# Kernel optimization log

Hardware: AMD Instinct MI355X
Metric: run time of the kernel (lower is better)

The kernel has to match this reference:

```python
"""Bidirectional hybrid encoder trunk: DEPTH parallel-head-group layers plus a final RMSNorm.

Each layer: h = RMSNorm(x); one combined input projection of h is split into three head groups
(differential attention with rotary, bidirectional order-2 Hyena, 4-head cross-attention into memory).
Every group output is multiplied by its own SiLU gate path, the groups are concatenated and sent
through one output projection, and the result is added to the residual stream.

Inputs:  x (BATCH, SEQ, D_MODEL), mem (BATCH, MEM_LEN, D_MODEL), per-layer parameters stacked on a
leading DEPTH axis.  Output: (BATCH, SEQ, D_MODEL).
"""
import math
import jax, jax.numpy as jnp
from jax import lax

D_MODEL = 1024
BATCH = 2
SEQ = 8192
DEPTH = 2

MEM_LEN = 256
GROUP_W = 512
D_MIX = 3 * GROUP_W
DA_HEADS = 4
DA_QK_DIM = GROUP_W // (2 * DA_HEADS)
DA_V_DIM = 2 * DA_QK_DIM
HY_CH = GROUP_W
HY_ORDER = 2
SHORT_K = 3
HF_EMB = 33
HF_BANDS = (HF_EMB - 1) // 2
HF_ORDER = 64
HF_OUT = HY_ORDER * 2 * HY_CH
HF_TARGET = 1e-2
HF_FAST = 0.3
HF_SLOW = 1.5
HF_GAIN = 0.03
MEM_HEADS = 4
MEM_HEAD_DIM = GROUP_W // MEM_HEADS
D_IN = 10 * GROUP_W
ROPE_THETA = 10000.0
Q_BLOCK = 128
EPS = 1e-6


def rms_norm(x, g):
    x32 = x.astype(jnp.float32)
    y = x32 * lax.rsqrt(jnp.mean(x32 * x32, axis=-1, keepdims=True) + EPS)
    return (y * g.astype(jnp.float32)).astype(x.dtype)


def rope_tables(seq_len, dim):
    pos = jnp.arange(seq_len, dtype=jnp.float32)
    inv_freq = ROPE_THETA ** (-jnp.arange(0, dim, 2, dtype=jnp.float32) / dim)
    ang = pos[:, None] * inv_freq[None, :]
    return jnp.cos(ang)[:, None, None, :], jnp.sin(ang)[:, None, None, :]


def apply_rope(x, cos, sin):
    x32 = x.astype(jnp.float32)
    x1, x2 = jnp.split(x32, 2, axis=-1)
    return jnp.concatenate([x1 * cos - x2 * sin, x2 * cos + x1 * sin], axis=-1).astype(x.dtype)


def diff_attention(q, k, v, lam):
    """q,k: (B,S,H,2,dk); v: (B,S,H,dv); bidirectional, swept over 128-query blocks."""
    b, s, h, _, dk = q.shape
    dv = v.shape[-1]
    scale = dk ** -0.5
    kh = k.transpose(0, 2, 1, 3, 4)
    vh = v.transpose(0, 2, 1, 3)
    nb = s // Q_BLOCK
    qb = q.transpose(0, 2, 1, 3, 4).reshape(b, h, nb, Q_BLOCK, 2, dk).transpose(2, 0, 1, 3, 4, 5)

    def block(q_blk):
        scores = jnp.einsum('bhqtd,bhktd->tbhqk', q_blk, kh).astype(jnp.float32) * scale
        p = jax.nn.softmax(scores, axis=-1)
        a = p[0] - lam * p[1]
        return jnp.einsum('bhqk,bhkv->bhqv', a.astype(vh.dtype), vh)

    o = lax.map(block, qb)
    return o.transpose(1, 0, 3, 2, 4).reshape(b, s, h, dv)


def short_conv(u, w, bias):
    c = u.shape[-1]
    y = lax.conv_general_dilated(
        u, w[:, None, :].astype(u.dtype), window_strides=(1,),
        padding=((SHORT_K // 2, SHORT_K // 2),),
        dimension_numbers=('NWC', 'WIO', 'NWC'), feature_group_count=c)
    return y + bias.astype(u.dtype)


def hyena_filters(seq_len, w1, b1, w2, b2, w3, b3, w4, freq):
    """Implicit filters over positions 0..L-1 -> (L, ORDER, 2 directions, C), float32."""
    t = jnp.linspace(0.0, 1.0, seq_len, dtype=jnp.float32)[:, None]
    w = 2.0 * math.pi * jnp.arange(seq_len, dtype=jnp.float32)[:, None] / seq_len
    f = jnp.linspace(1e-4, HF_BANDS - 1, HF_BANDS, dtype=jnp.float32)[None, :]
    z = jnp.concatenate([t, jnp.cos(f * w), -jnp.sin(f * w)], axis=-1)
    fr = freq.astype(jnp.float32)
    hdn = jnp.sin(fr * (z @ w1.astype(jnp.float32) + b1.astype(jnp.float32)))
    hdn = jnp.sin(fr * (hdn @ w2.astype(jnp.float32) + b2.astype(jnp.float32)))
    hdn = jnp.sin(fr * (hdn @ w3.astype(jnp.float32) + b3.astype(jnp.float32)))
    filt = (hdn @ w4.astype(jnp.float32)).reshape(seq_len, HY_ORDER, 2, HY_CH)
    max_decay = math.log(HF_TARGET) / HF_FAST
    min_decay = math.log(HF_TARGET) / HF_SLOW
    deltas = jnp.abs(jnp.linspace(min_decay, max_decay, HY_CH, dtype=jnp.float32))
    decay = jnp.stack([jnp.exp(-t * deltas), jnp.exp(-t * deltas[::-1])], axis=1)
    return filt * decay[:, None, :, :]


def bidir_fft_conv(u, h_fwd, h_bwd, d_skip):
    """y[n] = sum_t h_fwd[t] u[n-t] + sum_t h_bwd[t] u[n+t+1] + d*u[n]; FFT with zero padding to 2L.
    u: (B,L,C); h_fwd, h_bwd: (L,C); d_skip: (C,)."""
    seq_len, c = u.shape[1], u.shape[2]
    n_fft = 2 * seq_len
    kc = jnp.concatenate([h_fwd, jnp.zeros((1, c), jnp.float32), h_bwd[:seq_len - 1][::-1]], axis=0)
    k_f = jnp.fft.rfft(kc, n=n_fft, axis=0)
    u32 = u.astype(jnp.float32)
    u_f = jnp.fft.rfft(u32, n=n_fft, axis=1)
    y = jnp.fft.irfft(u_f * k_f[None], n=n_fft, axis=1)[:, :seq_len]
    return (y + u32 * d_skip.astype(jnp.float32)).astype(u.dtype)


def hybrid_layer(x, mem, layer_idx, cos, sin, g_norm, w_in, lq1, lk1, lq2, lk2, g_sub,
                 conv_w, conv_b, hf_w1, hf_b1, hf_w2, hf_b2, hf_w3, hf_b3, hf_w4, hf_freq,
                 hy_skip, g_mem, w_mem_kv, w_out):
    b, s, _ = x.shape
    h = rms_norm(x, g_norm)
    proj = h @ w_in
    gw = GROUP_W
    da_q, da_k, da_v, da_g, hy_u, hy_g, m_q, m_g = jnp.split(
        proj, [gw, 2 * gw, 3 * gw, 4 * gw, 7 * gw, 8 * gw, 9 * gw], axis=-1)

    q = apply_rope(da_q.reshape(b, s, DA_HEADS, 2, DA_QK_DIM), cos, sin)
    k = apply_rope(da_k.reshape(b, s, DA_HEADS, 2, DA_QK_DIM), cos, sin)
    v = da_v.reshape(b, s, DA_HEADS, DA_V_DIM)
    lam_init = 0.8 - 0.6 * math.exp(-0.3 * layer_idx)
    lam = (jnp.exp(jnp.sum(lq1.astype(jnp.float32) * lk1.astype(jnp.float32)))
           - jnp.exp(jnp.sum(lq2.astype(jnp.float32) * lk2.astype(jnp.float32))) + lam_init)
    o = diff_attention(q, k, v, lam)
    o = rms_norm(o, g_sub) * (1.0 - lam_init)
    y_a = o.reshape(b, s, gw) * jax.nn.silu(da_g)

    u = short_conv(hy_u, conv_w, conv_b)
    z, x1, x2 = jnp.split(u, 3, axis=-1)
    filt = hyena_filters(s, hf_w1, hf_b1, hf_w2, hf_b2, hf_w3, hf_b3, hf_w4, hf_freq)
    z = x1 * bidir_fft_conv(z, filt[:, 0, 0], filt[:, 0, 1], hy_skip[0])
    z = x2 * bidir_fft_conv(z, filt[:, 1, 0], filt[:, 1, 1], hy_skip[1])
    y_b = z * jax.nn.silu(hy_g)

    m = rms_norm(mem, g_mem)
    m_k, m_v = jnp.split(m @ w_mem_kv, 2, axis=-1)
    m_k = m_k.reshape(b, MEM_LEN, MEM_HEADS, MEM_HEAD_DIM)
    m_v = m_v.reshape(b, MEM_LEN, MEM_HEADS, MEM_HEAD_DIM)
    qm = m_q.reshape(b, s, MEM_HEADS, MEM_HEAD_DIM)
    sc = jnp.einsum('bshd,bmhd->bhsm', qm, m_k).astype(jnp.float32) * (MEM_HEAD_DIM ** -0.5)
    pm = jax.nn.softmax(sc, axis=-1)
    om = jnp.einsum('bhsm,bmhd->bshd', pm.astype(m_v.dtype), m_v).reshape(b, s, gw)
    y_c = om * jax.nn.silu(m_g)

    y = jnp.concatenate([y_a, y_b, y_c], axis=-1) @ w_out
    return x + y


def setup_inputs(seed: int = 0) -> dict:
    key = jax.random.key(seed)
    ks = jax.random.split(key, 26)
    f32 = jnp.float32

    def nrm(k, shape, scale):
        return jax.random.normal(k, shape, f32) * scale

    return {
        "x": nrm(ks[0], (BATCH, SEQ, D_MODEL), 1.0),
        "mem": nrm(ks[1], (BATCH, MEM_LEN, D_MODEL), 1.0),
        "g_norm": 1.0 + nrm(ks[2], (DEPTH, D_MODEL), 0.01),
        "w_in": nrm(ks[3], (DEPTH, D_MODEL, D_IN), D_MODEL ** -0.5),
        "da_lam_q1": nrm(ks[4], (DEPTH, DA_QK_DIM), 0.1),
        "da_lam_k1": nrm(ks[5], (DEPTH, DA_QK_DIM), 0.1),
        "da_lam_q2": nrm(ks[6], (DEPTH, DA_QK_DIM), 0.1),
        "da_lam_k2": nrm(ks[7], (DEPTH, DA_QK_DIM), 0.1),
        "da_subln_g": 1.0 + nrm(ks[8], (DEPTH, DA_V_DIM), 0.01),
        "hy_conv_w": nrm(ks[9], (DEPTH, SHORT_K, 3 * HY_CH), SHORT_K ** -0.5),
        "hy_conv_b": nrm(ks[10], (DEPTH, 3 * HY_CH), 0.02),
        "hf_w1": nrm(ks[11], (DEPTH, HF_EMB, HF_ORDER), HF_EMB ** -0.5),
        "hf_b1": nrm(ks[12], (DEPTH, HF_ORDER), 0.02),
        "hf_w2": nrm(ks[13], (DEPTH, HF_ORDER, HF_ORDER), HF_ORDER ** -0.5),
        "hf_b2": nrm(ks[14], (DEPTH, HF_ORDER), 0.02),
        "hf_w3": nrm(ks[15], (DEPTH, HF_ORDER, HF_ORDER), HF_ORDER ** -0.5),
        "hf_b3": nrm(ks[16], (DEPTH, HF_ORDER), 0.02),
        "hf_w4": nrm(ks[17], (DEPTH, HF_ORDER, HF_OUT), HF_GAIN * HF_ORDER ** -0.5),
        "hf_freq": 1.0 + nrm(ks[18], (DEPTH, HF_ORDER), 0.01),
        "hy_skip": nrm(ks[19], (DEPTH, HY_ORDER, HY_CH), 0.1),
        "g_mem": 1.0 + nrm(ks[20], (DEPTH, D_MODEL), 0.01),
        "w_mem_kv": nrm(ks[21], (DEPTH, D_MODEL, 2 * GROUP_W), D_MODEL ** -0.5),
        "w_out": nrm(ks[22], (DEPTH, D_MIX, D_MODEL), D_MIX ** -0.5),
        "g_final": 1.0 + nrm(ks[23], (D_MODEL,), 0.01),
    }


def reference(x, mem, g_norm, w_in, da_lam_q1, da_lam_k1, da_lam_q2, da_lam_k2, da_subln_g,
              hy_conv_w, hy_conv_b, hf_w1, hf_b1, hf_w2, hf_b2, hf_w3, hf_b3, hf_w4, hf_freq,
              hy_skip, g_mem, w_mem_kv, w_out, g_final):
    cos, sin = rope_tables(x.shape[1], DA_QK_DIM)
    for l in range(DEPTH):
        x = hybrid_layer(
            x, mem, l, cos, sin, g_norm[l], w_in[l],
            da_lam_q1[l], da_lam_k1[l], da_lam_q2[l], da_lam_k2[l], da_subln_g[l],
            hy_conv_w[l], hy_conv_b[l], hf_w1[l], hf_b1[l], hf_w2[l], hf_b2[l],
            hf_w3[l], hf_b3[l], hf_w4[l], hf_freq[l], hy_skip[l],
            g_mem[l], w_mem_kv[l], w_out[l])
    return rms_norm(x, g_final)
```

## Files before the change

kernel.hip:

```cpp
#include <hip/hip_runtime.h>
#include <hip/hip_bf16.h>
#include <hip/hip_cooperative_groups.h>
#include <cstdio>
#include <cstdint>
namespace cg = cooperative_groups;

typedef unsigned short u16;
using bf16x8 = __attribute__((ext_vector_type(8))) short;
using s16x4  = __attribute__((ext_vector_type(4))) short;
using f32x16 = __attribute__((ext_vector_type(16))) float;
using f32x4  = __attribute__((ext_vector_type(4))) float;
using u32x4  = __attribute__((ext_vector_type(4))) unsigned;
using u32x2  = __attribute__((ext_vector_type(2))) unsigned;

constexpr int DM = 1024, NB = 2, SEQ = 8192, NTOK = NB * SEQ, DEPTH = 2;
constexpr int GW = 512, DIN = 5120, DMIX = 1536, MEML = 256;
constexpr float EPS = 1e-6f;
constexpr int NPHASE = 11;
#define REP_HY 1
#define REP_OUT0 1
#define REP_CROSS 1
#define REP_NORM0 1
#define REP_ATT 1
#define REP_PROJ 1
// ... 261 lines not shown
      u16* o = (region == 0) ? P.Qp() : P.Kp();
#pragma unroll
      for (int mb = 0; mb < 4; ++mb)
#pragma unroll
        for (int r = 0; r < 16; ++r) {
          const int row = rbase + mb * 32 + crow(r, hi);
          const int pos = row & (SEQ - 1);
          const float c = P.ropeCp()[pos * 32 + r32], s = P.ropeSp()[pos * 32 + r32];
          const float x1 = acc[mb][0][r], x2 = acc[mb][1][r];
          const float qs = (region == 0) ? 0.125f * 1.4426950408889634f : 1.f;
          o[(size_t)row * GW + cl + r32] = f2bf((x1 * c - x2 * s) * qs);
          o[(size_t)row * GW + cl + 32 + r32] = f2bf((x2 * c + x1 * s) * qs);
        }
    } else if (region >= 4 && region <= 7) {
      const int hc0 = cbase - 2048;
#pragma unroll
      for (int mb = 0; mb < 4; ++mb)
#pragma unroll
        for (int nb2 = 0; nb2 < 2; ++nb2)
#pragma unroll
          for (int g = 0; g < 4; ++g) {
            const int row = rbase + mb * 32 + 8 * g + 4 * hi;
            const int b = row >> 13, s = row & (SEQ - 1);
            u32x2 w = {cvtpk(acc[mb][nb2][4 * g], acc[mb][nb2][4 * g + 1]), cvtpk(acc[mb][nb2][4 * g + 2], acc[mb][nb2][4 * g + 3])};
            *reinterpret_cast<u32x2*>(P.HYTp() + ((size_t)(b * 2048 + hc0 + nb2 * 32 + r32)) * SEQ + s) = w;
          }
    } else {
      u16* o = P.Qp() + (size_t)((region >= 8) ? region - 4 : region) * ((size_t)NTOK * GW);
#pragma unroll
      for (int mb = 0; mb < 4; ++mb)
#pragma unroll
        for (int r = 0; r < 16; ++r) {
          const size_t row = rbase + mb * 32 + crow(r, hi);
#pragma unroll
          for (int nb2 = 0; nb2 < 2; ++nb2) o[row * GW + cl + nb2 * 32 + r32] = f2bf(acc[mb][nb2][r] * ((region == 8) ? 0.088388347648318440f * 1.4426950408889634f : 1.f));
        }
    }
  }
  if (nm0 >= 0) G_WRITE(0);
#undef G_LOAD
#undef G_LOAD_AT
#undef G_WRITE
}

constexpr int KVBLK = 64;
constexpr size_t SHM_V = KVBLK * 128 * 2, SHM_K = KVBLK * 128 * 2;
constexpr float THR = 8.f;
#define KSWZ(row, colB) ((row) * 256 + ((colB) ^ (((row) & 7) << 4)))

template <int SCALE_I>
struct ScaleC {};

constexpr float THRL = 8.f * 1.4426950408889634f;
__device__ __forceinline__ void partialSM_first(f32x16& p0, f32x16& p1, float& m_reg, float& alpha) {
  float pmax = p0[0];
#pragma unroll
  for (int r = 1; r < 16; ++r) pmax = fmaxf(pmax, p0[r]);
#pragma unroll
  for (int r = 0; r < 16; ++r) pmax = fmaxf(pmax, p1[r]);
  { auto rr = __builtin_amdgcn_permlane32_swap(__float_as_uint(pmax), __float_as_uint(pmax), false, false);
    pmax = fmaxf(__uint_as_float(rr[0]), __uint_as_float(rr[1])); }
  m_reg += pmax; alpha = 1.f;
#pragma unroll
  for (int r = 0; r < 16; ++r) p0[r] -= pmax;
#pragma unroll
  for (int r = 0; r < 16; ++r) p1[r] -= pmax;
#pragma unroll
  for (int r = 0; r < 16; ++r) p0[r] = __builtin_amdgcn_exp2f(p0[r]);
}
__device__ __forceinline__ void finishSM(f32x16& p0, f32x16& p1, float alpha, float& l_reg, bf16x8& pa0, bf16x8& pa1, bf16x8& pa2, bf16x8& pa3) {
#pragma unroll
  for (int r = 0; r < 16; ++r) p1[r] = __builtin_amdgcn_exp2f(p1[r]);
  float ps = 0;
#pragma unroll
  for (int r = 0; r < 16; ++r) ps += p0[r];
#pragma unroll
  for (int r = 0; r < 16; ++r) ps += p1[r];
  { auto rr = __builtin_amdgcn_permlane32_swap(__float_as_uint(ps), __float_as_uint(ps), false, false);
    ps = __uint_as_float(rr[0]) + __uint_as_float(rr[1]); }
  l_reg = l_reg * alpha + ps;
#define PK4(P, BASE, OUT) do { unsigned a0 = cvtpk(P[BASE + 0], P[BASE + 1]), a1 = cvtpk(P[BASE + 2], P[BASE + 3]);   \
    unsigned b0 = cvtpk(P[BASE + 4], P[BASE + 5]), b1 = cvtpk(P[BASE + 6], P[BASE + 7]);                              \
    auto r0 = __builtin_amdgcn_permlane32_swap(a0, b0, false, false); auto r1 = __builtin_amdgcn_permlane32_swap(a1, b1, false, false); \
    u32x4 w = {r0[0], r1[0], r0[1], r1[1]}; OUT = *reinterpret_cast<bf16x8*>(&w); } while (0)
  PK4(p0, 0, pa0); PK4(p0, 8, pa1); PK4(p1, 0, pa2); PK4(p1, 8, pa3);
#undef PK4
}
template <int NKS>
__device__ __forceinline__ void qkt(f32x16& p0, f32x16& p1, const char* Ks, const bf16x8* qr, int r32, int hi, int kcolB, float minit) {
#pragma unroll
  for (int r = 0; r < 16; ++r) { p0[r] = minit; p1[r] = minit; }
#pragma unroll
  for (int d0 = 0; d0 < NKS; ++d0) { const int cb = kcolB + (d0 * 16 + hi * 8) * 2;
    bf16x8 b0 = *reinterpret_cast<const bf16x8*>(Ks + KSWZ(r32, cb));
    bf16x8 b1 = *reinterpret_cast<const bf16x8*>(Ks + KSWZ(32 + r32, cb));
    p0 = __builtin_amdgcn_mfma_f32_32x32x16_bf16(b0, qr[d0], p0, 0, 0, 0);
    p1 = __builtin_amdgcn_mfma_f32_32x32x16_bf16(b1, qr[d0], p1, 0, 0, 0); }
}
__device__ __forceinline__ int v_st(int k, int c) { const int kk = (k & ~0xC) | ((k & 4) << 1) | ((k & 8) >> 1); return ((kk >> 3) * 4 + (c >> 5)) * 512 + ((kk & 7) * 32 + (c & 31)) * 2; }
__device__ __forceinline__ int v_rd_base(int lane) { return ((lane & 3) << 3) | (((lane >> 2) & 3) << 6) | (((lane >> 4) & 1) << 5) | (((lane >> 5) & 1) << 8); }
constexpr int v_rd_off(int d0, int ks, int half) { return d0 * 512 + ks * 4096 + half * 2048; }
template <int OFF> __device__ __forceinline__ s16x4 tr_read(int vb) {
  s16x4 r; asm volatile("ds_read_b64_tr_b16 %0, %1 offset:%2" : "=&v"(r) : "v"(vb), "i"(OFF) : "memory"); return r;
}
template <int D0> __device__ __forceinline__ void pv_one(f32x16& od, int vb, bf16x8 pa0, bf16x8 pa1, bf16x8 pa2, bf16x8 pa3) {
  const s16x4 l0 = tr_read<v_rd_off(D0, 0, 0)>(vb), h0 = tr_read<v_rd_off(D0, 0, 1)>(vb), l1 = tr_read<v_rd_off(D0, 1, 0)>(vb), h1 = tr_read<v_rd_off(D0, 1, 1)>(vb);
  const s16x4 l2 = tr_read<v_rd_off(D0, 2, 0)>(vb), h2 = tr_read<v_rd_off(D0, 2, 1)>(vb), l3 = tr_read<v_rd_off(D0, 3, 0)>(vb), h3 = tr_read<v_rd_off(D0, 3, 1)>(vb);
  asm volatile("s_waitcnt lgkmcnt(0)" ::: "memory"); SBAR();
#define PK(L, H) (bf16x8){L[0], L[1], L[2], L[3], H[0], H[1], H[2], H[3]}
  od = __builtin_amdgcn_mfma_f32_32x32x16_bf16(pa0, PK(l0, h0), od, 0, 0, 0);
  od = __builtin_amdgcn_mfma_f32_32x32x16_bf16(pa1, PK(l1, h1), od, 0, 0, 0);
  od = __builtin_amdgcn_mfma_f32_32x32x16_bf16(pa2, PK(l2, h2), od, 0, 0, 0);
  od = __builtin_amdgcn_mfma_f32_32x32x16_bf16(pa3, PK(l3, h3), od, 0, 0, 0);
#undef PK
}
__device__ __forceinline__ void pv_d0(f32x16* o, int vb, bf16x8 pa0, bf16x8 pa1, bf16x8 pa2, bf16x8 pa3) {
  pv_one<0>(o[0], vb, pa0, pa1, pa2, pa3); pv_one<1>(o[1], vb, pa0, pa1, pa2, pa3); pv_one<2>(o[2], vb, pa0, pa1, pa2, pa3); pv_one<3>(o[3], vb, pa0, pa1, pa2, pa3);
}

__device__ __forceinline__ void pv_sm(f32x16* o, int vb, bf16x8 pa0, bf16x8 pa1, bf16x8 pa2, bf16x8 pa3,
                                      f32x16& p0, f32x16& p1, float& m_reg, float& alpha) {
  pv_one<0>(o[0], vb, pa0, pa1, pa2, pa3);
  float pmax = p0[0];
#pragma unroll
  for (int r = 1; r < 16; ++r) pmax = fmaxf(pmax, p0[r]);
  pv_one<1>(o[1], vb, pa0, pa1, pa2, pa3);
#pragma unroll
  for (int r = 0; r < 16; ++r) pmax = fmaxf(pmax, p1[r]);
  { auto rr = __builtin_amdgcn_permlane32_swap(__float_as_uint(pmax), __float_as_uint(pmax), false, false);
    pmax = fmaxf(__uint_as_float(rr[0]), __uint_as_float(rr[1])); }
  pv_one<2>(o[2], vb, pa0, pa1, pa2, pa3);
  if (__builtin_expect(__all(pmax <= THRL), 1)) { alpha = 1.f; }
  else {
    const float dl = fmaxf(pmax, 0.f);
    alpha = __builtin_amdgcn_exp2f(-dl); m_reg += dl;
#pragma unroll
    for (int r = 0; r < 16; ++r) p0[r] -= dl;
#pragma unroll
    for (int r = 0; r < 16; ++r) p1[r] -= dl;
  }
  pv_one<3>(o[3], vb, pa0, pa1, pa2, pa3);
#pragma unroll
  for (int r = 0; r < 16; ++r) p0[r] = __builtin_amdgcn_exp2f(p0[r]);
}

template <bool DIFF>
__device__ __forceinline__ void attn_item(const Params& P, int layer, const u16* __restrict__ Qlane, const u16* __restrict__ Kh, const u16* __restrict__ Vh,
                                          int seq, int tok0, int hcol, float lam, float post, char* lds, int TIDX) {
  constexpr int NKS = DIFF ? 4 : 8;
  constexpr int LDK = DIFF ? GW : DM;
  int tid = TIDX; asm volatile("" : "+v"(tid));
  const int wid = tid >> 6, lane = tid & 63, r32 = lane & 31, hi = lane >> 5;
  const int mp = DIFF ? (wid >> 2) : 0;
  char* V_lds = lds; char* K_lds = lds + 2 * SHM_V;
  float* ws = (float*)(lds + 2 * SHM_V + 2 * SHM_K) + wid * 64; float* li_l = ws; float* al_l = ws + 32;
  float m_reg = 0.f, l_reg = 0; f32x16 o[4];
#pragma unroll
  for (int d = 0; d < 4; ++d) o[d] = f32x16{};
  bf16x8 qr[NKS];
#pragma unroll
  for (int d0 = 0; d0 < NKS; ++d0) qr[d0] = *reinterpret_cast<const bf16x8*>(Qlane + d0 * 16);
  const int kcolB = mp * 128;
  const int sr = tid >> 4, sc = (tid & 15) * 8, vst0 = v_st(sr, sc), vst1 = v_st(32 + sr, sc);
  const int vb0 = (int)(uintptr_t)V_lds + v_rd_base(lane);
  constexpr int SD = DIFF ? 2 : 1;
  struct { bf16x8 vs0, vs1, ks0, ks1; } sr_[SD];
#define SLOAD(i, k0) do { sr_[i].vs0 = *reinterpret_cast<const bf16x8*>(&Vh[(long)((k0) + sr) * LDK + sc]); sr_[i].vs1 = *reinterpret_cast<const bf16x8*>(&Vh[(long)((k0) + 32 + sr) * LDK + sc]); \
    sr_[i].ks0 = *reinterpret_cast<const bf16x8*>(&Kh[(long)((k0) + sr) * LDK + sc]); sr_[i].ks1 = *reinterpret_cast<const bf16x8*>(&Kh[(long)((k0) + 32 + sr) * LDK + sc]); } while (0)
#define SWRITE(b, i) do { *(bf16x8*)(V_lds + (b) * SHM_V + vst0) = sr_[i].vs0;          \
    *(bf16x8*)(V_lds + (b) * SHM_V + vst1) = sr_[i].vs1; int kc = sc * 2;               \
    *(bf16x8*)(K_lds + (b) * SHM_K + KSWZ(sr, kc)) = sr_[i].ks0;                       \
    *(bf16x8*)(K_lds + (b) * SHM_K + KSWZ(32 + sr, kc)) = sr_[i].ks1; } while (0)
#define SWAIT() do { if constexpr (SD == 2) asm volatile("s_waitcnt vmcnt(4)" ::: "memory"); else asm volatile("s_waitcnt vmcnt(0)" ::: "memory"); } while (0)
#define RESC(a) do { if (__any((a) < 1.f)) { if (hi == 0) al_l[r32] = (a); asm volatile("s_waitcnt lgkmcnt(0)" ::: "memory"); \
    _Pragma("unroll") for (int d = 0; d < 4; ++d) _Pragma("unroll") for (int r = 0; r < 16; ++r) o[d][r] *= al_l[crow(r, hi)]; } } while (0)
  f32x16 pA0, pA1, pB0, pB1; float alA, alB; bf16x8 pa0, pa1, pa2, pa3; const int NT = seq / KVBLK;
  constexpr int SE = 0, SO = SD - 1;
  __syncthreads();
  SLOAD(SE, 0); asm volatile("s_waitcnt vmcnt(0)" ::: "memory"); SWRITE(0, SE); __syncthreads();
  qkt<NKS>(pA0, pA1, K_lds, qr, r32, hi, kcolB, 0.f); partialSM_first(pA0, pA1, m_reg, alA);
  SLOAD(SO, KVBLK); if constexpr (SD == 2) { if (2 < NT) SLOAD(SE, 2 * KVBLK); }
  SWAIT(); SWRITE(1, SO); __syncthreads();
  for (int j = 1; j + 1 < NT; j += 2) {
    SBAR(); qkt<NKS>(pB0, pB1, K_lds + SHM_K, qr, r32, hi, kcolB, -m_reg);
    finishSM(pA0, pA1, alA, l_reg, pa0, pa1, pa2, pa3); SBAR();
    SLOAD(SO, (j + SD) * KVBLK); SBAR();
    pv_sm(o, vb0, pa0, pa1, pa2, pa3, pB0, pB1, m_reg, alB);
    __syncthreads(); SWAIT(); SWRITE(0, SE);
    RESC(alB); __syncthreads();
    SBAR(); qkt<NKS>(pA0, pA1, K_lds, qr, r32, hi, kcolB, -m_reg);
    finishSM(pB0, pB1, alB, l_reg, pa0, pa1, pa2, pa3); SBAR();
    if (SD == 1 || j + 3 < NT) SLOAD(SE, (j + 1 + SD) * KVBLK); SBAR();
    pv_sm(o, vb0 + (int)SHM_V, pa0, pa1, pa2, pa3, pA0, pA1, m_reg, alA);
    __syncthreads(); SWAIT(); SWRITE(1, SO);
    RESC(alA); __syncthreads();
  }
  SBAR(); qkt<NKS>(pB0, pB1, K_lds + SHM_K, qr, r32, hi, kcolB, -m_reg);
  finishSM(pA0, pA1, alA, l_reg, pa0, pa1, pa2, pa3); SBAR();
  pv_sm(o, vb0, pa0, pa1, pa2, pa3, pB0, pB1, m_reg, alB);
  __syncthreads(); RESC(alB);
  finishSM(pB0, pB1, alB, l_reg, pa0, pa1, pa2, pa3); SBAR();
  pv_d0(o, vb0 + (int)SHM_V, pa0, pa1, pa2, pa3);
  if (hi == 0) li_l[r32] = l_reg; asm volatile("s_waitcnt lgkmcnt(0)" ::: "memory");
  float rli[16];
#pragma unroll
  for (int r = 0; r < 16; ++r) rli[r] = __builtin_amdgcn_rcpf(li_l[crow(r, hi)]);
  if (DIFF) {
    const int qw = wid & 3;
    float* X = (float*)lds;
    __syncthreads();
    if (mp == 1) {
#pragma unroll
      for (int r = 0; r < 16; ++r)
#pragma unroll
        for (int d0 = 0; d0 < 4; ++d0) X[(qw * 32 + crow(r, hi)) * 128 + d0 * 32 + r32] = o[d0][r] * rli[r];
    }
    __syncthreads();
    if (mp == 0) {
      float ss[16];
#pragma unroll
      for (int r = 0; r < 16; ++r) {
        float s2 = 0;
#pragma unroll
        for (int d0 = 0; d0 < 4; ++d0) { const float v = o[d0][r] * rli[r] - lam * X[(qw * 32 + crow(r, hi)) * 128 + d0 * 32 + r32]; o[d0][r] = v; s2 += v * v; }
        ss[r] = s2;
      }
#pragma unroll
      for (int r = 0; r < 16; ++r) {
#pragma unroll
        for (int m = 16; m >= 1; m >>= 1) ss[r] += __shfl_xor(ss[r], m);
      }
      float gs[4];
#pragma unroll
      for (int d0 = 0; d0 < 4; ++d0) gs[d0] = P.g_sub[layer * 128 + d0 * 32 + r32] * post;
#pragma unroll
      for (int r = 0; r < 16; ++r) {
        const float rs = rsqrtf(ss[r] * (1.f / 128.f) + EPS);
        const size_t tok = tok0 + crow(r, hi);
#pragma unroll
        for (int d0 = 0; d0 < 4; ++d0) {
          const size_t idx = tok * GW + hcol + d0 * 32 + r32;
          const float g = bf2f(P.GAp()[idx]);
          P.YAp()[idx] = f2bf(o[d0][r] * rs * gs[d0] * silu(g));
        }
      }
    }
    __syncthreads();
  } else {
#pragma unroll
    for (int r = 0; r < 16; ++r) {
      const size_t tok = tok0 + crow(r, hi);
#pragma unroll
      for (int d0 = 0; d0 < 4; ++d0) {
        const size_t idx = tok * GW + hcol + d0 * 32 + r32;
        const float g = bf2f(P.MGp()[idx]);
        P.GAp()[idx] = f2bf(o[d0][r] * rli[r] * silu(g));
      }
    }
    __syncthreads();
  }
#undef SLOAD
#undef SWRITE
#undef SWAIT
#undef RESC
}

__device__ __forceinline__ void phase_attn(const Params& P, int layer, char* lds, int TIDX, int BIDX) {
  const int wid = TIDX >> 6, lane = TIDX & 63, r32 = lane & 31, hi = lane >> 5;
  float d1 = P.lq1[layer * 64 + lane] * P.lk1[layer * 64 + lane], d2 = P.lq2[layer * 64 + lane] * P.lk2[layer * 64 + lane];
  d1 = wave_sum(d1); d2 = wave_sum(d2);
  const float lam_init = 0.8f - 0.6f * expf(-0.3f * (float)layer);
  const float lam = expf(d1) - expf(d2) + lam_init;
  const float post = 1.f - lam_init;
  const int nb = gridDim.x;
#pragma unroll 1
  for (int rep = 0; rep < REP_ATT; ++rep)
  for (int it = BIDX; it < 512; it += nb) {
    const int bh = it & 7, qb = it >> 3, b = bh >> 2, h = bh & 3;
    const int mp = wid >> 2, qw = wid & 3;
    const int tok0 = b * SEQ + qb * 128 + qw * 32;
    const u16* Qlane = P.Qp() + (size_t)(tok0 + r32) * GW + h * 128 + mp * 64 + hi * 8;
    const u16* Kh = P.Kp() + (size_t)(b * SEQ) * GW + h * 128;
    const u16* Vh = P.Vp() + (size_t)(b * SEQ) * GW + h * 128;
    attn_item<true>(P, layer, Qlane, Kh, Vh, SEQ, tok0, h * 128, lam, post, lds, TIDX);
  }
  if (layer == 0) {
    for (int it = BIDX; it < 16; it += nb) { const int r = it & 7; if (it < 8) gemm_tile<2>(P, 0, (r >> 2) * 256, (r & 3) * 256, lds, TIDX); else gemm_tile<2>(P, 1, (r >> 2) * 256, (r & 3) * 256, lds, TIDX); }
  }
}

__device__ __forceinline__ constexpr float CW(int k) {
  switch (k & 31) {
    case 0: return 1.f; case 1: return 0.98078528040323043f; case 2: return 0.92387953251128674f; case 3: return 0.83146961230254524f;
    case 4: return 0.70710678118654752f; case 5: return 0.55557023301960218f; case 6: return 0.38268343236508978f; case 7: return 0.19509032201612825f;
    case 8: return 0.f; case 9: return -0.19509032201612825f; case 10: return -0.38268343236508978f; case 11: return -0.55557023301960218f;
    case 12: return -0.70710678118654752f; case 13: return -0.83146961230254524f; case 14: return -0.92387953251128674f; case 15: return -0.98078528040323043f;
    default: return -1.f; }
}
__device__ __forceinline__ constexpr float SWc(int k) {
  switch (k & 31) {
    case 0: return 0.f; case 1: return 0.19509032201612825f; case 2: return 0.38268343236508978f; case 3: return 0.55557023301960218f;
    case 4: return 0.70710678118654752f; case 5: return 0.83146961230254524f; case 6: return 0.92387953251128674f; case 7: return 0.98078528040323043f;
    case 8: return 1.f; case 9: return 0.98078528040323043f; case 10: return 0.92387953251128674f; case 11: return 0.83146961230254524f;
    case 12: return 0.70710678118654752f; case 13: return 0.55557023301960218f; case 14: return 0.38268343236508978f; case 15: return 0.19509032201612825f;
    default: return 0.f; }
}
__device__ __forceinline__ constexpr int brev5(int p) { return ((p & 1) << 4) | ((p & 2) << 2) | (p & 4) | ((p & 8) >> 2) | ((p & 16) >> 4); }
__device__ __forceinline__ int fsw(int a) { return a ^ (((a >> 5) & 15) | (((a >> 9) & 1) << 4)); }

using f2 = __attribute__((ext_vector_type(2))) float;
__device__ __forceinline__ f2 cmul_neg(f2 d, float c, float s) { return d * c + f2{d[1], -d[0]} * s; }
__device__ __forceinline__ f2 cmul_pos(f2 d, float c, float s) { return d * c + f2{-d[1], d[0]} * s; }
template <int R, bool INV, int OFF>
__device__ __forceinline__ void fft_net(f2 (&x)[32]) {
  constexpr int LOGR = (R == 32) ? 5 : 4;
  if (!INV) {
#pragma unroll
    for (int lg = LOGR - 1; lg >= 0; --lg) {
      const int h = 1 << lg;
#pragma unroll
      for (int i = 0; i < R; ++i) {
        if (i & h) continue;
        const int k = (i & (h - 1)) * (16 / h);
        const f2 a = x[OFF + i], b = x[OFF + i + h];
        x[OFF + i] = a + b;
        const f2 d = a - b;
        if (k == 0) x[OFF + i + h] = d;
        else if (k == 8) x[OFF + i + h] = f2{d[1], -d[0]};
        else x[OFF + i + h] = cmul_neg(d, CW(k), SWc(k));
      }
    }
  } else {
#pragma unroll
    for (int lg = 0; lg < LOGR; ++lg) {
      const int h = 1 << lg;
#pragma unroll
      for (int i = 0; i < R; ++i) {
        if (i & h) continue;
        const int k = (i & (h - 1)) * (16 / h);
        const f2 a = x[OFF + i], B = x[OFF + i + h];
        f2 b;
        if (k == 0) b = B;
        else if (k == 8) b = f2{-B[1], B[0]};
        else b = cmul_pos(B, CW(k), SWc(k));
        x[OFF + i] = a + b; x[OFF + i + h] = a - b;
      }
    }
  }
}
template <bool INV, int LOGN>
__device__ __forceinline__ void twiddle32(f2 (&x)[32], int j) {
  asm volatile("" : "+v"(j));
  const float turns = (float)j * (1.f / (float)(1 << LOGN));
  const float c1 = __builtin_amdgcn_cosf(turns), s1 = __builtin_amdgcn_sinf(turns);
  const f2 w2 = {c1 * c1 - s1 * s1, 2.f * c1 * s1};
  f2 we = {1.f, 0.f}, wo = {c1, s1};
#pragma unroll
  for (int r = 1; r < 32; ++r) {
    f2 w;
    if (r & 1) { w = wo; wo = cmul_pos(wo, w2[0], w2[1]); }
    else { we = cmul_pos(we, w2[0], w2[1]); w = we; }
    const int p = brev5(r);
    x[p] = INV ? cmul_pos(x[p], w[0], w[1]) : cmul_neg(x[p], w[0], w[1]);
  }
}
__device__ __forceinline__ void fft_fwd_p0(f2 (&x)[32], f2* D, int t) {
  asm volatile("" : "+v"(t));
  fft_net<32, false, 0>(x);
  twiddle32<false, 14>(x, t);
  const int e0 = t ^ ((t >> 5) & 15), e1 = e0 ^ 16;
#pragma unroll
  for (int p = 0; p < 32; ++p) D[p * 512 + ((p & 1) ? e1 : e0)] = x[p];
}
__device__ __forceinline__ void fft_fwd_p1(f2 (&x)[32], f2* D, int t) {
  asm volatile("" : "+v"(t));
  const int j = t & 15, blk = t >> 4, b0 = blk * 512 + ((blk & 1) << 4), b1 = b0 ^ 16;
#pragma unroll
  for (int q = 0; q < 32; ++q) x[q] = D[((q & 1) ? b1 : b0) + (q >> 1) * 32 + (j ^ (q >> 1))];
  fft_net<32, false, 0>(x);
  twiddle32<false, 9>(x, j);
#pragma unroll
  for (int p = 0; p < 32; ++p) D[((p & 1) ? b1 : b0) + (p >> 1) * 32 + (j ^ (p >> 1))] = x[p];
}
__device__ __forceinline__ void fft_p2_load(f2 (&x)[32], f2* D, int t) {
  asm volatile("" : "+v"(t));
#pragma unroll
  for (int u = 0; u < 2; ++u) {
    const int B = u * 512 + t, hb = (B * 16) ^ (((B >> 5) & 1) << 4), m4 = (B >> 1) & 15;
#pragma unroll
    for (int q = 0; q < 16; ++q) x[u * 16 + q] = D[hb + (q ^ m4)];
  }
  fft_net<16, false, 0>(x); fft_net<16, false, 16>(x);
}
__device__ __forceinline__ void fft_p2_inv_store(f2 (&x)[32], f2* D, int t) {
  asm volatile("" : "+v"(t));
  fft_net<16, true, 0>(x); fft_net<16, true, 16>(x);
#pragma unroll
  for (int u = 0; u < 2; ++u) {
    const int B = u * 512 + t, hb = (B * 16) ^ (((B >> 5) & 1) << 4), m4 = (B >> 1) & 15;
#pragma unroll
    for (int q = 0; q < 16; ++q) D[hb + (q ^ m4)] = x[u * 16 + q];
  }
}
__device__ __forceinline__ void fft_inv_p1(f2 (&x)[32], f2* D, int t) {
  asm volatile("" : "+v"(t));
  const int j = t & 15, blk = t >> 4, b0 = blk * 512 + ((blk & 1) << 4), b1 = b0 ^ 16;
#pragma unroll
  for (int q = 0; q < 32; ++q) x[q] = D[((q & 1) ? b1 : b0) + (q >> 1) * 32 + (j ^ (q >> 1))];
  twiddle32<true, 9>(x, j);
  fft_net<32, true, 0>(x);
#pragma unroll
  for (int p = 0; p < 32; ++p) D[((p & 1) ? b1 : b0) + (p >> 1) * 32 + (j ^ (p >> 1))] = x[p];
}
__device__ __forceinline__ void fft_inv_p0(f2 (&x)[32], f2* D, int t) {
  asm volatile("" : "+v"(t));
  const int e0 = t ^ ((t >> 5) & 15), e1 = e0 ^ 16;
#pragma unroll
  for (int q = 0; q < 32; ++q) x[q] = D[q * 512 + ((q & 1) ? e1 : e0)];
  twiddle32<true, 14>(x, t);
  fft_net<32, true, 0>(x);
}

__device__ __forceinline__ float sc_val(const u16* __restrict__ hy, int s, float w0, float w1, float w2, float bias) {
  const int sl = s > 0 ? s - 1 : 0, sr2 = s < SEQ - 1 ? s + 1 : SEQ - 1;
  const float c = bf2f(hy[s]);
  const float l = bf2f(hy[sl]) * (s > 0 ? 1.f : 0.f);
  const float r = bf2f(hy[sr2]) * (s < SEQ - 1 ? 1.f : 0.f);
  return w0 * l + w1 * c + w2 * r + bias;
}

constexpr int STG_B = 16416, STG_COL = 2 * STG_B;
__device__ __forceinline__ void stage_col(const u16* __restrict__ hy0, const u16* __restrict__ hy1, int col, char* lds, int off, int t) {
  const u32x4* g0 = reinterpret_cast<const u32x4*>(hy0 + (size_t)col * SEQ);
  const u32x4* g1 = reinterpret_cast<const u32x4*>(hy1 + (size_t)col * SEQ);
  const u32x4 a0 = g0[t], a1 = g0[t + 512], b0 = g1[t], b1 = g1[t + 512];
  char* s0 = lds + off + 16; char* s1 = s0 + STG_B;
  *reinterpret_cast<u32x4*>(s0 + t * 16) = a0; *reinterpret_cast<u32x4*>(s0 + (t + 512) * 16) = a1;
  *reinterpret_cast<u32x4*>(s1 + t * 16) = b0; *reinterpret_cast<u32x4*>(s1 + (t + 512) * 16) = b1;
  if (t < 2) { char* sb = t ? s1 : s0; *reinterpret_cast<u16*>(sb - 2) = 0; *reinterpret_cast<u16*>(sb + 16384) = 0; }
}
__device__ __forceinline__ float sc_lds(const char* base, int s, float w0, float w1, float w2, float bias) {
  const u16* p = reinterpret_cast<const u16*>(base);
  return w0 * bf2f(p[s - 1]) + w1 * bf2f(p[s]) + w2 * bf2f(p[s + 1]) + bias;
}

__device__ __forceinline__ void hyena_channel(const Params& P, int layer, int c, char* lds, int TIDX, int BIDX) {
  f2* D = (f2*)lds; float* kcl = (float*)lds; float* wl = (float*)(lds + 131072);
  int t = TIDX; asm volatile("" : "+v"(t));
  const float* cw = P.conv_w + (size_t)layer * 3 * 1536; const float* cb = P.conv_b + (size_t)layer * 1536;
  const u16* hy0 = P.HYTp(); const u16* hy1 = P.HYTp() + (size_t)2048 * SEQ;
  const float min_decay = -3.0701134573253944f, max_decay = -15.350567286626972f;
  const float dF = fabsf(min_decay + (max_decay - min_decay) * ((float)c / 511.f));
  const float dB = fabsf(min_decay + (max_decay - min_decay) * ((float)(511 - c) / 511.f));
  typedef _Float16 h2_t __attribute__((ext_vector_type(2)));
  h2_t* KFH = reinterpret_cast<h2_t*>(P.Kp()) + (size_t)BIDX * 32768 + t * 32;
  {
    float* kcl1 = (float*)(lds + 65536);
    __syncthreads();
    {
      int tf = t; asm volatile("" : "+v"(tf));
      const int lane = tf & 63, r32 = lane & 31, hi = lane >> 5, wv = tf >> 6;
      bf16x8 af[4];
#pragma unroll
      for (int ks = 0; ks < 4; ++ks) {
        float wv8[8];
#pragma unroll
        for (int i = 0; i < 8; ++i) {
          const int rr = r32 & 3;
          const float x = P.hf_w4[((size_t)layer * 64 + ks * 16 + hi * 8 + i) * 2048 + (rr >> 1) * 1024 + (rr & 1) * 512 + c];
          wv8[i] = (r32 < 4) ? x : 0.f;
        }
        u32x4 w = {cvtpk(wv8[0], wv8[1]), cvtpk(wv8[2], wv8[3]), cvtpk(wv8[4], wv8[5]), cvtpk(wv8[6], wv8[7])};
        af[ks] = *reinterpret_cast<bf16x8*>(&w);
      }
      const u16* hb = reinterpret_cast<const u16*>(P.hdnp()) + ((size_t)layer * SEQ + wv * 1024 + r32) * 64 + hi * 8;
#pragma unroll 1
      for (int g = 0; g < 4; ++g) {
        bf16x8 bfr[8][4];
#pragma unroll
        for (int pb = 0; pb < 8; ++pb)
#pragma unroll
          for (int ks = 0; ks < 4; ++ks) bfr[pb][ks] = *reinterpret_cast<const bf16x8*>(hb + (size_t)((g * 8 + pb) * 32) * 64 + ks * 16);
#pragma unroll
        for (int pb = 0; pb < 8; ++pb) {
          f32x16 acc = f32x16{};
#pragma unroll
          for (int ks = 0; ks < 4; ++ks) acc = __builtin_amdgcn_mfma_f32_32x32x16_bf16(af[ks], bfr[pb][ks], acc, 0, 0, 0);
          if (hi == 0) {
            const int tt = wv * 1024 + (g * 8 + pb) * 32 + r32; const float tl = (float)tt * (1.f / 8191.f);
            const float ef = __expf(-tl * dF), eb = (tt == SEQ - 1) ? 0.f : __expf(-tl * dB);
            kcl[tt] = acc[0] * ef; kcl[16383 - tt] = acc[1] * eb;
            kcl1[tt] = acc[2] * ef; kcl1[16383 - tt] = acc[3] * eb;
          }
        }
      }
    }
    __syncthreads();
    f2 x[32];
#pragma unroll
    for (int q = 0; q < 32; ++q) x[q] = f2{kcl[q * 512 + t], kcl1[q * 512 + t]};
    __syncthreads();
    fft_fwd_p0(x, D, t); __syncthreads();
    fft_fwd_p1(x, D, t); __syncthreads();
    fft_p2_load(x, D, t);
    {
      int tx = t; asm volatile("" : "+v"(tx));
#pragma unroll
      for (int u = 0; u < 2; ++u) {
        const int B = u * 512 + tx, hb = (B * 16) ^ (((B >> 5) & 1) << 4), m4 = (B >> 1) & 15;
#pragma unroll
        for (int q = 0; q < 16; ++q) D[hb + (q ^ m4)] = x[u * 16 + q];
      }
      __syncthreads();
#pragma unroll
      for (int u = 0; u < 2; ++u)
#pragma unroll
        for (int q = 0; q < 16; ++q) {
          const unsigned a = (unsigned)((u * 512 + tx) * 16 + q);
          const unsigned kfreq = __builtin_bitreverse32(a) >> 18;
          const unsigned ap = __builtin_bitreverse32((16384u - kfreq) & 16383u) >> 18;
          const f2 v = D[fsw((int)ap)];
          const float wr = x[u * 16 + q][0], wi = x[u * 16 + q][1];
          h2_t k0 = {(_Float16)(0.5f * (wr + v[0])), (_Float16)(0.5f * (wi - v[1]))};
          h2_t k1 = {(_Float16)(0.5f * (wi + v[1])), (_Float16)(0.5f * (v[0] - wr))};
          KFH[u * 16 + q] = k0; KFH[16384 + u * 16 + q] = k1;
        }
    }
  }
  float zr[16], zi[16];
  {
    const float w0 = cw[c], w1 = cw[1536 + c], w2 = cw[3072 + c], bb = cb[c];
    __syncthreads();
    stage_col(hy0, hy1, c, lds, 0, t);
    __syncthreads();
#pragma unroll
    for (int q = 0; q < 16; ++q) { const int s = q * 512 + t; zr[q] = sc_lds(lds + 16, s, w0, w1, w2, bb); zi[q] = sc_lds(lds + 16 + STG_B, s, w0, w1, w2, bb); }
  }
#pragma unroll 1
  for (int order = 0; order < 2; ++order) {
    const h2_t* KF = KFH + order * 16384;
    f2 x[32];
#pragma unroll
    for (int q = 0; q < 16; ++q) { x[q] = f2{zr[q], zi[q]}; x[q + 16] = f2{0.f, 0.f}; }
    __syncthreads();
    fft_fwd_p0(x, D, t); __syncthreads();
    fft_fwd_p1(x, D, t); __syncthreads();
    fft_p2_load(x, D, t);
#pragma unroll
    for (int q = 0; q < 32; ++q) { const h2_t kh = KF[q]; const float k0 = (float)kh[0] * (1.f / 16384.f), k1 = (float)kh[1] * (1.f / 16384.f); x[q] = cmul_pos(x[q], k0, k1); }
    fft_p2_inv_store(x, D, t); __syncthreads();
    fft_inv_p1(x, D, t); __syncthreads();
    fft_inv_p0(x, D, t);
    int te = t; asm volatile("" : "+v"(te));
    const float skip = P.hy_skip[((size_t)layer * 2 + order) * 512 + c];
    const int xc = (order == 0 ? 512 : 1024) + c;
    const float w0 = cw[xc], w1 = cw[1536 + xc], w2 = cw[3072 + xc], bb = cb[xc];
    __syncthreads();
    stage_col(hy0, hy1, xc, lds, 0, te);
    if (order == 1) stage_col(hy0, hy1, 1536 + c, lds, STG_COL, te);
    __syncthreads();
    if (order == 0) {
#pragma unroll
      for (int q = 0; q < 16; ++q) {
        const int s = q * 512 + te;
        const float x0 = sc_lds(lds + 16, s, w0, w1, w2, bb), x1 = sc_lds(lds + 16 + STG_B, s, w0, w1, w2, bb);
        zr[q] = x0 * (x[q][0] + skip * zr[q]); zi[q] = x1 * (x[q][1] + skip * zi[q]);
      }
    } else {
#pragma unroll
      for (int q = 0; q < 16; ++q) {
        const int s = q * 512 + te;
        const float x0 = sc_lds(lds + 16, s, w0, w1, w2, bb), x1 = sc_lds(lds + 16 + STG_B, s, w0, w1, w2, bb);
        const float g0 = bf2f(reinterpret_cast<const u16*>(lds + STG_COL + 16)[s]), g1 = bf2f(reinterpret_cast<const u16*>(lds + STG_COL + 16 + STG_B)[s]);
        P.YBp()[(size_t)s * GW + c] = f2bf(x0 * (x[q][0] + skip * zr[q]) * silu(g0));
        P.YBp()[(size_t)(SEQ + s) * GW + c] = f2bf(x1 * (x[q][1] + skip * zi[q]) * silu(g1));
      }
    }
  }
}

__device__ __forceinline__ void phase_hyena_cross(const Params& P, int layer, char* lds, int TIDX, int BIDX) {
  const int nb = gridDim.x;
#pragma unroll 1
  for (int rep = 0; rep < REP_HY; ++rep)
  for (int ci = BIDX; ci < GW; ci += nb) {
    const int c = (nb == 256) ? 64 * (BIDX & 7) + 2 * (BIDX >> 3) + (ci >> 8) : ci;
    hyena_channel(P, layer, c, lds, TIDX, BIDX);
  }
  __syncthreads();
  const int wid = TIDX >> 6, lane = TIDX & 63, r32 = lane & 31, hi = lane >> 5;
#pragma unroll 1
  for (int rep = 0; rep < REP_CROSS; ++rep)
  for (int it = BIDX; it < 256; it += nb) {
    const int h = it & 3, blk = it >> 2;
    const int tok0 = blk * 256 + wid * 32, b = tok0 >> 13;
    const u16* Qlane = P.MQp() + (size_t)(tok0 + r32) * GW + h * 128 + hi * 8;
    const u16* Kh = P.MemKVp() + ((size_t)layer * NB * MEML + b * MEML) * DM + h * 128;
    attn_item<false>(P, layer, Qlane, Kh, Kh + GW, MEML, tok0, h * 128, 0.f, 1.f, lds, TIDX);
  }
}

template <int PH>
__device__ __forceinline__ void run_phase(const Params& P, char* lds, int wave_s) {
  int TIDX = (wave_s << 6) | (int)__builtin_amdgcn_mbcnt_hi(~0u, __builtin_amdgcn_mbcnt_lo(~0u, 0u)); asm volatile("" : "+v"(TIDX));
  int BIDX = blockIdx.x; asm volatile("" : "+s"(BIDX));
  const int nb = gridDim.x, bid = BIDX;
  if constexpr (PH == 0) {
#pragma unroll 1
    for (int rep = 0; rep < REP_PREP; ++rep) phase_prep(P, lds, TIDX, BIDX); }
  else {
    constexpr int layer = (PH - 1) / 5, sub = (PH - 1) % 5;
    if constexpr (sub == 0) {
#pragma unroll 1
      for (int rep = 0; rep < REP_PROJ; ++rep)
      { bool pre = false;
        for (int it = bid; it < 64 * 20; it += nb) { const int tn = it >> 6, tm = it & 63; const int nx = it + nb; const bool hn = nx < 64 * 20;
          gemm_tile<0>(P, layer, tm * 256, tn * 256, lds, TIDX, pre, hn ? (nx & 63) * 256 : -1, hn ? (nx >> 6) * 256 : 0); pre = hn; } }
    } else if constexpr (sub == 1) {
      phase_attn(P, layer, lds, TIDX, BIDX);
    } else if constexpr (sub == 2) {
      phase_hyena_cross(P, layer, lds, TIDX, BIDX);
    } else if constexpr (sub == 3) {
#pragma unroll 1
      for (int rep = 0; rep < (layer == 0 ? REP_OUT0 : 1); ++rep)
      for (int it = bid; it < 64 * 4; it += nb) { const int tn = it >> 6, tm = it & 63; gemm_tile<1>(P, layer, tm * 256, tn * 256, lds, TIDX); }
    } else {
      const int wid = TIDX >> 6, lane = TIDX & 63;
      if constexpr (layer == 0) {
#pragma unroll 1
        for (int rep = 0; rep < REP_NORM0; ++rep)
        for (int it = bid; it < NTOK / 8; it += nb) { const int row = it * 8 + wid; norm_row_bf16(P.out + (size_t)row * DM, P.g_norm + DM, P.Hp() + (size_t)row * DM, lane); }
      } else {
        for (int it = bid; it < NTOK / 8; it += nb) { const int row = it * 8 + wid; norm_row_f32(P.out + (size_t)row * DM, P.g_final, lane); }
      }
    }
  }
}

#define XB_TMO      128
#define XB_XCNT(j)  (256  + 64 * (j))
#define XB_XSUB(j)  (1280 + 64 * (j))
#define XB_XGEN(j)  (2304 + 64 * (j))
#define XB_TOP      3328
#define XB_TOPGEN   3392
#define XCD_BAR_WORDS 3456
#define XB_SPIN_CAP (1u << 18)
#define LAS __attribute__((address_space(3)))

__device__ __forceinline__ unsigned xb_ld(unsigned* p)              { return __hip_atomic_load(p, __ATOMIC_RELAXED, __HIP_MEMORY_SCOPE_AGENT); }
__device__ __forceinline__ unsigned xb_add(unsigned* p, unsigned v) { return __hip_atomic_fetch_add(p, v, __ATOMIC_RELAXED, __HIP_MEMORY_SCOPE_AGENT); }
__device__ __forceinline__ unsigned xb_xcc_id() { return (unsigned)__builtin_amdgcn_s_getreg((3 << 11) | 20) & 0xFu; }
#define XB_SPIN(cond, bar) do { unsigned _sp = 0; while (cond) { __builtin_amdgcn_s_sleep(1); \
    if ((++_sp & 255u) == 0u) { if (xb_ld(&(bar)[XB_TMO])) break; if (_sp > XB_SPIN_CAP) { atomicAdd(&(bar)[XB_TMO], 1u); break; } } } } while (0)

struct XcdBarrier {
    unsigned* bar; unsigned x;
    volatile LAS unsigned* st;
};

__device__ __forceinline__ XcdBarrier xcd_barrier_post(unsigned* bar, volatile LAS unsigned* st) {
    XcdBarrier b; b.bar = bar; b.x = xb_xcc_id(); b.st = st;
    if (threadIdx.x == 0) (void)xb_add(&bar[XB_XCNT(b.x)], 1u);
    return b;
}
__device__ __forceinline__ void xcd_barrier_complete(unsigned* bar, unsigned x, unsigned& nloc, unsigned& nx) {
    const unsigned G = gridDim.x * gridDim.y * gridDim.z;
    unsigned sum, cnt, mine, sp = 0u;
    for (;;) {
        sum = 0u; cnt = 0u; mine = 0u;
#pragma unroll
        for (unsigned j = 0; j < 16; ++j) { const unsigned c = xb_ld(&bar[XB_XCNT(j)]); sum += c; cnt += (c > 0u) ? 1u : 0u; mine = (j == x) ? c : mine; }
        if (sum == G) break;
        __builtin_amdgcn_s_sleep(1);
        if ((++sp & 255u) == 0u) { if (xb_ld(&bar[XB_TMO])) break; if (sp > XB_SPIN_CAP) { atomicAdd(&bar[XB_TMO], 1u); break; } }
    }
    nloc = mine > 0u ? mine : 1u; nx = cnt > 0u ? cnt : 1u;
}

__device__ __forceinline__ void xcd_barrier(const XcdBarrier& b) {
    asm volatile("s_waitcnt vmcnt(0)" ::: "memory");
    __syncthreads();
    if (threadIdx.x == 0) {
        unsigned* bar = b.bar;
        __builtin_amdgcn_s_waitcnt(0);
        unsigned nloc = b.st[0], nx = b.st[1];
        if (nloc == 0u) { xcd_barrier_complete(bar, b.x, nloc, nx); b.st[0] = nloc; b.st[1] = nx; }
        const unsigned old = xb_add(&bar[XB_XSUB(b.x)], 1u);
        const unsigned gen = old / nloc;
        if (old + 1u == (gen + 1u) * nloc) {
            __builtin_amdgcn_fence(__ATOMIC_RELEASE, "agent");
            asm volatile("s_waitcnt vmcnt(0)" ::: "memory");
            const unsigned og = xb_add(&bar[XB_TOP], 1u);
            const unsigned tg = og / nx;
            if (og + 1u == (tg + 1u) * nx) xb_add(&bar[XB_TOPGEN], 1u);
            else XB_SPIN(xb_ld(&bar[XB_TOPGEN]) == tg, bar);
            __builtin_amdgcn_fence(__ATOMIC_ACQUIRE, "agent");
            xb_add(&bar[XB_XGEN(b.x)], 1u);
            asm volatile("s_waitcnt vmcnt(0)" ::: "memory");
        } else {
            XB_SPIN(xb_ld(&bar[XB_XGEN(b.x)]) == gen, bar);
            __builtin_amdgcn_fence(__ATOMIC_ACQUIRE, "agent");
            asm volatile("s_waitcnt vmcnt(0)" ::: "memory");
        }
    }
    __syncthreads();
}

template <bool SINGLE>
__global__ __launch_bounds__(512) void mega(Params P) {
  extern __shared__ __attribute__((aligned(16))) char lds[];
  const int wave_s = __builtin_amdgcn_readfirstlane((int)threadIdx.x >> 6);
  if constexpr (SINGLE) {
    cg::grid_group grid = cg::this_grid();
    __shared__ unsigned xb_st[4];
    if (threadIdx.x < 4) xb_st[threadIdx.x] = 0u;
    __syncthreads();
    const XcdBarrier xb = xcd_barrier_post((unsigned*)(P.ws + (size_t)232 * 1048576), (volatile LAS unsigned*)xb_st);
    if (P.phase_hi < 0) grid.sync();
    run_phase<0>(P, lds, wave_s); xcd_barrier(xb);
    run_phase<1>(P, lds, wave_s); xcd_barrier(xb);
    run_phase<2>(P, lds, wave_s); xcd_barrier(xb);
    run_phase<3>(P, lds, wave_s); xcd_barrier(xb);
    run_phase<4>(P, lds, wave_s); xcd_barrier(xb);
    run_phase<5>(P, lds, wave_s); xcd_barrier(xb);
    run_phase<6>(P, lds, wave_s); xcd_barrier(xb);
    run_phase<7>(P, lds, wave_s); xcd_barrier(xb);
    run_phase<8>(P, lds, wave_s); xcd_barrier(xb);
    run_phase<9>(P, lds, wave_s); xcd_barrier(xb);
// ... 50 lines not shown
```

Measured before the change: 2.456 ms.

## Triple-buffer attention K/V LDS tiles and read Hyena short-conv inputs from global

The attention K/V staging moves from two LDS buffers to three, rotating indices so the next tile can be written while the previous one is still being read. This removes one block-wide barrier per half-iteration. Separately, the Hyena path drops its LDS staging of input columns (with the barriers around it) and reads the short-conv neighbours straight from global memory, inserting periodic SBARs instead. The trade-off is more LDS for attention and possibly less coalesced, redundant global reads in Hyena.

Result: no change. 2.442 ms (-0.6%).

```diff
diff --git a/kernel.hip b/kernel.hip
--- a/kernel.hip
+++ b/kernel.hip
@@ -437,8 +437,8 @@
   int tid = TIDX; asm volatile("" : "+v"(tid));
   const int wid = tid >> 6, lane = tid & 63, r32 = lane & 31, hi = lane >> 5;
   const int mp = DIFF ? (wid >> 2) : 0;
-  char* V_lds = lds; char* K_lds = lds + 2 * SHM_V;
-  float* ws = (float*)(lds + 2 * SHM_V + 2 * SHM_K) + wid * 64; float* li_l = ws; float* al_l = ws + 32;
+  char* V_lds = lds; char* K_lds = lds + 3 * SHM_V;
+  float* ws = (float*)(lds + 3 * SHM_V + 3 * SHM_K) + wid * 64; float* li_l = ws; float* al_l = ws + 32;
   float m_reg = 0.f, l_reg = 0; f32x16 o[4];
 #pragma unroll
   for (int d = 0; d < 4; ++d) o[d] = f32x16{};
@@ -466,26 +466,30 @@
   qkt<NKS>(pA0, pA1, K_lds, qr, r32, hi, kcolB, 0.f); partialSM_first(pA0, pA1, m_reg, alA);
   SLOAD(SO, KVBLK); if constexpr (SD == 2) { if (2 < NT) SLOAD(SE, 2 * KVBLK); }
   SWAIT(); SWRITE(1, SO); __syncthreads();
+  int bp = 0, bc = 1;
   for (int j = 1; j + 1 < NT; j += 2) {
-    SBAR(); qkt<NKS>(pB0, pB1, K_lds + SHM_K, qr, r32, hi, kcolB, -m_reg);
+    int bn = (bc == 2) ? 0 : bc + 1;
+    SBAR(); qkt<NKS>(pB0, pB1, K_lds + bc * (int)SHM_K, qr, r32, hi, kcolB, -m_reg);
     finishSM(pA0, pA1, alA, l_reg, pa0, pa1, pa2, pa3); SBAR();
     SLOAD(SO, (j + SD) * KVBLK); SBAR();
-    pv_sm(o, vb0, pa0, pa1, pa2, pa3, pB0, pB1, m_reg, alB);
-    __syncthreads(); SWAIT(); SWRITE(0, SE);
+    pv_sm(o, vb0 + bp * (int)SHM_V, pa0, pa1, pa2, pa3, pB0, pB1, m_reg, alB);
+    SWAIT(); SWRITE(bn, SE);
     RESC(alB); __syncthreads();
-    SBAR(); qkt<NKS>(pA0, pA1, K_lds, qr, r32, hi, kcolB, -m_reg);
+    bp = bc; bc = bn; bn = (bc == 2) ? 0 : bc + 1;
+    SBAR(); qkt<NKS>(pA0, pA1, K_lds + bc * (int)SHM_K, qr, r32, hi, kcolB, -m_reg);
     finishSM(pB0, pB1, alB, l_reg, pa0, pa1, pa2, pa3); SBAR();
     if (SD == 1 || j + 3 < NT) SLOAD(SE, (j + 1 + SD) * KVBLK); SBAR();
-    pv_sm(o, vb0 + (int)SHM_V, pa0, pa1, pa2, pa3, pA0, pA1, m_reg, alA);
-    __syncthreads(); SWAIT(); SWRITE(1, SO);
+    pv_sm(o, vb0 + bp * (int)SHM_V, pa0, pa1, pa2, pa3, pA0, pA1, m_reg, alA);
+    SWAIT(); SWRITE(bn, SO);
     RESC(alA); __syncthreads();
-  }
-  SBAR(); qkt<NKS>(pB0, pB1, K_lds + SHM_K, qr, r32, hi, kcolB, -m_reg);
+    bp = bc; bc = bn;
+  }
+  SBAR(); qkt<NKS>(pB0, pB1, K_lds + bc * (int)SHM_K, qr, r32, hi, kcolB, -m_reg);
   finishSM(pA0, pA1, alA, l_reg, pa0, pa1, pa2, pa3); SBAR();
-  pv_sm(o, vb0, pa0, pa1, pa2, pa3, pB0, pB1, m_reg, alB);
-  __syncthreads(); RESC(alB);
+  pv_sm(o, vb0 + bp * (int)SHM_V, pa0, pa1, pa2, pa3, pB0, pB1, m_reg, alB);
+  RESC(alB);
   finishSM(pB0, pB1, alB, l_reg, pa0, pa1, pa2, pa3); SBAR();
-  pv_d0(o, vb0 + (int)SHM_V, pa0, pa1, pa2, pa3);
+  pv_d0(o, vb0 + bc * (int)SHM_V, pa0, pa1, pa2, pa3);
   if (hi == 0) li_l[r32] = l_reg; asm volatile("s_waitcnt lgkmcnt(0)" ::: "memory");
   float rli[16];
 #pragma unroll
@@ -714,21 +718,6 @@
   return w0 * l + w1 * c + w2 * r + bias;
 }
 
-constexpr int STG_B = 16416, STG_COL = 2 * STG_B;
-__device__ __forceinline__ void stage_col(const u16* __restrict__ hy0, const u16* __restrict__ hy1, int col, char* lds, int off, int t) {
-  const u32x4* g0 = reinterpret_cast<const u32x4*>(hy0 + (size_t)col * SEQ);
-  const u32x4* g1 = reinterpret_cast<const u32x4*>(hy1 + (size_t)col * SEQ);
-  const u32x4 a0 = g0[t], a1 = g0[t + 512], b0 = g1[t], b1 = g1[t + 512];
-  char* s0 = lds + off + 16; char* s1 = s0 + STG_B;
-  *reinterpret_cast<u32x4*>(s0 + t * 16) = a0; *reinterpret_cast<u32x4*>(s0 + (t + 512) * 16) = a1;
-  *reinterpret_cast<u32x4*>(s1 + t * 16) = b0; *reinterpret_cast<u32x4*>(s1 + (t + 512) * 16) = b1;
-  if (t < 2) { char* sb = t ? s1 : s0; *reinterpret_cast<u16*>(sb - 2) = 0; *reinterpret_cast<u16*>(sb + 16384) = 0; }
-}
-__device__ __forceinline__ float sc_lds(const char* base, int s, float w0, float w1, float w2, float bias) {
-  const u16* p = reinterpret_cast<const u16*>(base);
-  return w0 * bf2f(p[s - 1]) + w1 * bf2f(p[s]) + w2 * bf2f(p[s + 1]) + bias;
-}
-
 __device__ __forceinline__ void hyena_channel(const Params& P, int layer, int c, char* lds, int TIDX, int BIDX) {
   f2* D = (f2*)lds; float* kcl = (float*)lds; float* wl = (float*)(lds + 131072);
   int t = TIDX; asm volatile("" : "+v"(t));
@@ -815,11 +804,8 @@
   float zr[16], zi[16];
   {
     const float w0 = cw[c], w1 = cw[1536 + c], w2 = cw[3072 + c], bb = cb[c];
-    __syncthreads();
-    stage_col(hy0, hy1, c, lds, 0, t);
-    __syncthreads();
-#pragma unroll
-    for (int q = 0; q < 16; ++q) { const int s = q * 512 + t; zr[q] = sc_lds(lds + 16, s, w0, w1, w2, bb); zi[q] = sc_lds(lds + 16 + STG_B, s, w0, w1, w2, bb); }
+#pragma unroll
+    for (int q = 0; q < 16; ++q) { const int s = q * 512 + t; zr[q] = sc_val(hy0 + (size_t)c * SEQ, s, w0, w1, w2, bb); zi[q] = sc_val(hy1 + (size_t)c * SEQ, s, w0, w1, w2, bb); if ((q & 3) == 3) SBAR(); }
   }
 #pragma unroll 1
   for (int order = 0; order < 2; ++order) {
@@ -840,25 +826,23 @@
     const float skip = P.hy_skip[((size_t)layer * 2 + order) * 512 + c];
     const int xc = (order == 0 ? 512 : 1024) + c;
     const float w0 = cw[xc], w1 = cw[1536 + xc], w2 = cw[3072 + xc], bb = cb[xc];
-    __syncthreads();
-    stage_col(hy0, hy1, xc, lds, 0, te);
-    if (order == 1) stage_col(hy0, hy1, 1536 + c, lds, STG_COL, te);
-    __syncthreads();
     if (order == 0) {
 #pragma unroll
       for (int q = 0; q < 16; ++q) {
         const int s = q * 512 + te;
-        const float x0 = sc_lds(lds + 16, s, w0, w1, w2, bb), x1 = sc_lds(lds + 16 + STG_B, s, w0, w1, w2, bb);
+        const float x0 = sc_val(hy0 + (size_t)xc * SEQ, s, w0, w1, w2, bb), x1 = sc_val(hy1 + (size_t)xc * SEQ, s, w0, w1, w2, bb);
         zr[q] = x0 * (x[q][0] + skip * zr[q]); zi[q] = x1 * (x[q][1] + skip * zi[q]);
+        if ((q & 3) == 3) SBAR();
       }
     } else {
 #pragma unroll
       for (int q = 0; q < 16; ++q) {
         const int s = q * 512 + te;
-        const float x0 = sc_lds(lds + 16, s, w0, w1, w2, bb), x1 = sc_lds(lds + 16 + STG_B, s, w0, w1, w2, bb);
-        const float g0 = bf2f(reinterpret_cast<const u16*>(lds + STG_COL + 16)[s]), g1 = bf2f(reinterpret_cast<const u16*>(lds + STG_COL + 16 + STG_B)[s]);
+        const float x0 = sc_val(hy0 + (size_t)xc * SEQ, s, w0, w1, w2, bb), x1 = sc_val(hy1 + (size_t)xc * SEQ, s, w0, w1, w2, bb);
+        const float g0 = bf2f(hy0[(size_t)(1536 + c) * SEQ + s]), g1 = bf2f(hy1[(size_t)(1536 + c) * SEQ + s]);
         P.YBp()[(size_t)s * GW + c] = f2bf(x0 * (x[q][0] + skip * zr[q]) * silu(g0));
         P.YBp()[(size_t)(SEQ + s) * GW + c] = f2bf(x1 * (x[q][1] + skip * zi[q]) * silu(g1));
+        if ((q & 3) == 3) SBAR();
       }
     }
   }
```
